# Kernel tuning notes

Hardware: AMD Instinct MI355X
Metric: run time of the kernel (lower is better)

Reference implementation:

```python
"""Hybrid interleaved decoder trunk: 4 post-norm (DeepNorm) layers alternating RWKV-7 time mixing (layers 0, 2) and causal differential attention with a shared T5 relative-position bias (layers 1, 3). Every layer is followed by a gated MLP with a causal depthwise conv (width 3) on the gate branch.
Input  x: (BATCH, SEQ, D_MODEL) float32.
Output   : (BATCH, SEQ, D_MODEL) float32.
"""
import math
import jax, jax.numpy as jnp
from jax import lax

D_MODEL = 2048
BATCH = 2
SEQ = 8192
DEPTH = 4

N_MIXERS = 2
N_RWKV = (DEPTH + 1) // 2
N_DIFF = DEPTH // 2
RWKV_HEAD = 64
RWKV_HEADS = D_MODEL // RWKV_HEAD
LORA_DECAY = 96
LORA_AAA = 96
LORA_MV = 64
LORA_GATE = 128
GN_EPS = 64e-5
DIFF_QK = 128
DIFF_V = 256
DIFF_HEADS = D_MODEL // DIFF_V
Q_BLOCK = 128
REL_BUCKETS = 32
REL_MAX_EXACT = 16
REL_MAX_DIST = 128
D_FF = ((8 * D_MODEL // 3 + 127) // 128) * 128
CONV_W = 3
LN_EPS = 1e-5
ALPHA = (2 * DEPTH) ** 0.25
BETA = (8 * DEPTH) ** -0.25


def layer_norm(x, g, b):
    xf = x.astype(jnp.float32)
    mu = xf.mean(-1, keepdims=True)
    var = jnp.square(xf - mu).mean(-1, keepdims=True)
    return ((xf - mu) * lax.rsqrt(var + LN_EPS) * g + b).astype(x.dtype)


def token_shift(x):
    return jnp.pad(x, ((0, 0), (1, 0), (0, 0)))[:, :-1]


def wkv7_scan(r, decay, k, v, a_vec, b_vec):
    """RWKV-7 state recurrence. All inputs (B, T, H, N). State S: (B, H, N_v, N_k).
    S_t = S_{t-1} (diag(w_t) + a_t^T b_t) + v_t^T k_t ;  y_t = S_t r_t."""
    B, T, H, N = r.shape

    def step(S, inp):
        r_t, w_t, k_t, v_t, a_t, b_t = inp
        sa = jnp.einsum('bhij,bhj->bhi', S, a_t)
        S = S * w_t[:, :, None, :] + sa[..., None] * b_t[:, :, None, :] + v_t[..., None] * k_t[:, :, None, :]
        y = jnp.einsum('bhij,bhj->bhi', S, r_t)
        return S, y

    xs = tuple(jnp.moveaxis(t.astype(jnp.float32), 1, 0) for t in (r, decay, k, v, a_vec, b_vec))
    S0 = jnp.zeros((B, H, N, N), jnp.float32)
    _, y = lax.scan(step, S0, xs)
    return jnp.moveaxis(y, 0, 1)


def rwkv7_mix(x, v_first, vres, mu, w_rkv, w0, w1, w2, a0, a1, a2, g1, g2, k_k, k_a, r_k, lnx_g, lnx_b, w_o):
    B, T, D = x.shape
    H, N = RWKV_HEADS, RWKV_HEAD
    xx = token_shift(x) - x
    xr, xw, xk, xv, xa, xg = (x + xx * mu[i] for i in range(6))
    r = xr @ w_rkv[0]
    k = xk @ w_rkv[1]
    v = xv @ w_rkv[2]
    w = -jax.nn.softplus(-(w0 + jnp.tanh(xw @ w1) @ w2)) - 0.5
    if vres is None:
        v_first = v
    else:
        v0, v1, v2 = vres
        v = v + (v_first - v) * jax.nn.sigmoid(v0 + (xv @ v1) @ v2)
    a = jax.nn.sigmoid(a0 + (xa @ a1) @ a2)
    g = jax.nn.sigmoid(xg @ g1) @ g2
    kk = (k * k_k).reshape(B, T, H, N).astype(jnp.float32)
    kk = kk / jnp.maximum(jnp.sqrt(jnp.sum(kk * kk, -1, keepdims=True)), 1e-12)
    k = k * (1 + (a - 1) * k_a)
    r_h = r.reshape(B, T, H, N)
    k_h = k.reshape(B, T, H, N)
    v_h = v.reshape(B, T, H, N)
    a_h = a.reshape(B, T, H, N).astype(jnp.float32)
    decay = jnp.exp(-jnp.exp(w.astype(jnp.float32))).reshape(B, T, H, N)
    y = wkv7_scan(r_h, decay, k_h, v_h, -kk, kk * a_h)
    mean = y.mean(-1, keepdims=True)
    var = jnp.square(y - mean).mean(-1, keepdims=True)
    y = ((y - mean) * lax.rsqrt(var + GN_EPS)).reshape(B, T, D) * lnx_g + lnx_b
    bonus = jnp.sum(r_h * k_h * r_k, -1, keepdims=True) * v_h
    y = (y + bonus.reshape(B, T, D)).astype(x.dtype)
    return (y * g) @ w_o, v_first


def rel_bucket(dist):
    n = jnp.maximum(dist, 0)
    large = REL_MAX_EXACT + (jnp.log(jnp.maximum(n, 1).astype(jnp.float32) / REL_MAX_EXACT)
                             / math.log(REL_MAX_DIST / REL_MAX_EXACT)
                             * (REL_BUCKETS - REL_MAX_EXACT)).astype(jnp.int32)
    large = jnp.minimum(large, REL_BUCKETS - 1)
    return jnp.where(n < REL_MAX_EXACT, n, large)


def diff_attn_mix(x, w_qkv, lam, subln_g, w_o, rel_bias, lambda_init):
    B, T, D = x.shape
    H = DIFF_HEADS
    q, k, v = jnp.split(x @ w_qkv, 3, axis=-1)
    q = q.reshape(B, T, H, 2, DIFF_QK) * (DIFF_QK ** -0.5)
    k = k.reshape(B, T, H, 2, DIFF_QK)
    v = v.reshape(B, T, H, DIFF_V)
    lamf = lam.astype(jnp.float32)
    lam_full = jnp.exp(jnp.sum(lamf[0] * lamf[1])) - jnp.exp(jnp.sum(lamf[2] * lamf[3])) + lambda_init
    k_pos = jnp.arange(T)
    n_blk = T // Q_BLOCK

    def block(i):
        start = i * Q_BLOCK
        q_blk = lax.dynamic_slice_in_dim(q, start, Q_BLOCK, axis=1)
        s = jnp.einsum('bqhcd,bkhcd->bhcqk', q_blk, k).astype(jnp.float32)
        dist = (start + jnp.arange(Q_BLOCK))[:, None] - k_pos[None, :]
        bias = jnp.transpose(rel_bias[rel_bucket(dist)], (2, 0, 1))
        s = s + bias[None, :, None].astype(jnp.float32)
        s = jnp.where(dist >= 0, s, -1e30)
        p = jax.nn.softmax(s, axis=-1)
        attn = p[:, :, 0] - lam_full * p[:, :, 1]
        return jnp.einsum('bhqk,bkhd->bqhd', attn.astype(v.dtype), v)

    o = lax.map(block, jnp.arange(n_blk))
    o = jnp.moveaxis(o, 0, 1).reshape(B, T, H, DIFF_V).astype(jnp.float32)
    o = o * lax.rsqrt(jnp.mean(o * o, -1, keepdims=True) + LN_EPS) * subln_g * (1.0 - lambda_init)
    return o.reshape(B, T, D).astype(x.dtype) @ w_o


def conv_glu(x, w_up, conv_w, conv_b, w_down):
    T = x.shape[1]
    u, g = jnp.split(x @ w_up, 2, axis=-1)
    gp = jnp.pad(g, ((0, 0), (CONV_W - 1, 0), (0, 0)))
    gc = conv_b
    for j in range(CONV_W):
        gc = gc + gp[:, j:j + T] * conv_w[j]
    return (u * jax.nn.gelu(gc)) @ w_down


def setup_inputs(seed: int = 0) -> dict:
    key = jax.random.key(seed)
    ks = iter(jax.random.split(key, 40))
    nrm = lambda shape, s: jax.random.normal(next(ks), shape, jnp.float32) * s
    D, H, N, F = D_MODEL, RWKV_HEADS, RWKV_HEAD, D_FF
    nv = max(N_RWKV - 1, 1)
    ramp = (jnp.arange(D, dtype=jnp.float32) / (D - 1)) ** 0.85
    return {
        "x": nrm((BATCH, SEQ, D), 1.0),
        "ln_g": 1.0 + nrm((DEPTH, 2, D), 0.05),
        "ln_b": nrm((DEPTH, 2, D), 0.02),
        "rw_mu": jax.random.uniform(next(ks), (N_RWKV, 6, D), jnp.float32),
        "rw_w_rkv": nrm((N_RWKV, 3, D, D), D ** -0.5),
        "rw_w0": -6.0 + 5.0 * ramp[None] + nrm((N_RWKV, D), 0.1),
        "rw_w1": nrm((N_RWKV, D, LORA_DECAY), D ** -0.5),
        "rw_w2": nrm((N_RWKV, LORA_DECAY, D), 0.1 * LORA_DECAY ** -0.5),
        "rw_a0": nrm((N_RWKV, D), 0.1),
        "rw_a1": nrm((N_RWKV, D, LORA_AAA), D ** -0.5),
        "rw_a2": nrm((N_RWKV, LORA_AAA, D), 0.3 * LORA_AAA ** -0.5),
        "rw_v0": nrm((nv, D), 0.1),
        "rw_v1": nrm((nv, D, LORA_MV), D ** -0.5),
        "rw_v2": nrm((nv, LORA_MV, D), 0.3 * LORA_MV ** -0.5),
        "rw_g1": nrm((N_RWKV, D, LORA_GATE), D ** -0.5),
        "rw_g2": nrm((N_RWKV, LORA_GATE, D), LORA_GATE ** -0.5),
        "rw_k_k": 0.85 + nrm((N_RWKV, D), 0.05),
        "rw_k_a": 1.0 + nrm((N_RWKV, D), 0.05),
        "rw_r_k": nrm((N_RWKV, H, N), 0.1),
        "rw_lnx_g": 1.0 + nrm((N_RWKV, D), 0.05),
        "rw_lnx_b": nrm((N_RWKV, D), 0.02),
        "rw_w_o": nrm((N_RWKV, D, D), BETA * D ** -0.5),
        "da_w_qkv": nrm((N_DIFF, D, 3 * D), D ** -0.5),
        "da_lam": nrm((N_DIFF, 4, DIFF_QK), 0.1),
        "da_subln_g": 1.0 + nrm((N_DIFF, DIFF_V), 0.05),
        "da_w_o": nrm((N_DIFF, D, D), BETA * D ** -0.5),
        "rel_bias": nrm((REL_BUCKETS, DIFF_HEADS), 0.5),
        "ff_w_up": nrm((DEPTH, D, 2 * F), D ** -0.5),
        "ff_conv_w": nrm((DEPTH, CONV_W, F), CONV_W ** -0.5),
        "ff_conv_b": nrm((DEPTH, F), 0.02),
        "ff_w_down": nrm((DEPTH, F, D), BETA * F ** -0.5),
    }


def reference(x, ln_g, ln_b, rw_mu, rw_w_rkv, rw_w0, rw_w1, rw_w2, rw_a0, rw_a1, rw_a2,
              rw_v0, rw_v1, rw_v2, rw_g1, rw_g2, rw_k_k, rw_k_a, rw_r_k, rw_lnx_g, rw_lnx_b, rw_w_o,
              da_w_qkv, da_lam, da_subln_g, da_w_o, rel_bias,
              ff_w_up, ff_conv_w, ff_conv_b, ff_w_down):
    v_first = None
    for i in range(DEPTH):
        j = i // N_MIXERS
        if i % N_MIXERS == 0:
            vres = None if j == 0 else (rw_v0[j - 1], rw_v1[j - 1], rw_v2[j - 1])
            h, v_first = rwkv7_mix(x, v_first, vres, rw_mu[j], rw_w_rkv[j], rw_w0[j], rw_w1[j], rw_w2[j],
                                   rw_a0[j], rw_a1[j], rw_a2[j], rw_g1[j], rw_g2[j], rw_k_k[j], rw_k_a[j],
                                   rw_r_k[j], rw_lnx_g[j], rw_lnx_b[j], rw_w_o[j])
        else:
            lambda_init = 0.8 - 0.6 * math.exp(-0.3 * i)
            h = diff_attn_mix(x, da_w_qkv[j], da_lam[j], da_subln_g[j], da_w_o[j], rel_bias, lambda_init)
        x = layer_norm(ALPHA * x + h, ln_g[i, 0], ln_b[i, 0])
        x = layer_norm(ALPHA * x + conv_glu(x, ff_w_up[i], ff_conv_w[i], ff_conv_b[i], ff_w_down[i]),
                       ln_g[i, 1], ln_b[i, 1])
    return x
```

## Files before the change

kernel.hip:

```cpp
#include <hip/hip_runtime.h>
#include <hip/hip_cooperative_groups.h>
#include <cstdio>
namespace cg = cooperative_groups;

#define LAS __attribute__((address_space(3)))
#define GAS __attribute__((address_space(1)))
typedef _Float16 h16;
typedef _Float16 h16x8 __attribute__((ext_vector_type(8)));
typedef _Float16 h16x4 __attribute__((ext_vector_type(4)));
typedef float f32x4 __attribute__((ext_vector_type(4)));
typedef float f32x2 __attribute__((ext_vector_type(2)));
typedef float f32x16 __attribute__((ext_vector_type(16)));
typedef unsigned u32x4 __attribute__((ext_vector_type(4)));

constexpr int MTOK = 16384, DM = 2048, SEQ = 8192, FF = 5504, LDC1 = 7168;
constexpr float ALPHA = 1.681792830507429f;
constexpr float LOG2E = 1.4426950408889634f;
constexpr float QSCALE = 0.08838834764831845f * LOG2E;
constexpr int LDS_BYTES = 157696;
#define PROBE_MASK 0x0000

constexpr size_t W_B1 = 0, W_B2 = 29360128, W_WO = 33554432, W_UP = 41943040, W_DN = 87031808;
constexpr size_t WS_W16 = 0, WS_X = 117440512, WS_PRE = WS_X + 134217728, WS_XH = WS_PRE + 134217728, WS_VF = WS_XH + 67108864,
                 WS_R1 = WS_VF + 67108864, WS_R2 = WS_R1 + 402653184, WS_Y = WS_R2 + 234881024, WS_BAR = WS_Y + 134217728, WS_END = WS_BAR + 16384;
// ... 326 lines not shown
                        const float g = acc[ai][1][m][n][e];
                        r1[n][e] = dpp_f<0x121>(g); r2[n][e] = dpp_f<0x122>(g);
                        const float g1 = fr >= 1 ? r1[n][e] : p1[n][e], g2 = fr >= 2 ? r2[n][e] : p2[n][e];
                        const float gc = bb[n][e] + g2 * w0[n][e] + g1 * w1[n][e] + g * w2[n][e];
                        o[n][e] = gelu_mul(acc[ai][0][m][n][e], gc);
                    }
                if (m > 0 || fr >= 2) *(u32x4*)(ACT + (size_t)row * FF + f0) = pack8(o[0], o[1]);
                if (m == 0 && fr < 2) { h16* sp = SIDE + ((size_t)(row >> 6) * 4 + 2 + fr) * (2 * FF) + f0;
                    *(u32x4*)sp = pack8(acc[ai][0][m][0], acc[ai][0][m][1]); *(u32x4*)(sp + FF) = pack8(acc[ai][1][m][0], acc[ai][1][m][1]); }
                if (m == 3 && fr >= 14) { h16* sp = SIDE + ((size_t)(row >> 6) * 4 + (fr - 14)) * (2 * FF) + FF + f0;
                    *(u32x4*)sp = pack8(acc[ai][1][m][0], acc[ai][1][m][1]); }
#pragma unroll
                for (int n = 0; n < 2; ++n) { p1[n] = r1[n]; p2[n] = r2[n]; }
            }
        }
    }
};
__device__ __forceinline__ void convfix_phase(const h16* SIDE, h16* ACT, const float* cw, const float* cb) {
    constexpr int NCG = FF / 8, NT = 256 * 2 * NCG;
    for (int task = obid() * 512 + otid(); task < NT; task += gridDim.x * 512) {
        const int cgi = task % NCG, j = (task / NCG) & 1, gidx = task / (2 * NCG), f = cgi * 8;
        const bool first = (gidx & 127) == 0;
        const h16* cur = SIDE + ((size_t)gidx * 4 + 2 + j) * (2 * FF) + f;
        const h16x8 uh = *(const h16x8*)cur, g0h = *(const h16x8*)(cur + FF);
        h16x8 g1h = {}, g2h = {};
        if (j == 0) { if (!first) { g1h = *(const h16x8*)(SIDE + ((size_t)(gidx - 1) * 4 + 1) * (2 * FF) + FF + f); g2h = *(const h16x8*)(SIDE + ((size_t)(gidx - 1) * 4 + 0) * (2 * FF) + FF + f); } }
        else { g1h = *(const h16x8*)(SIDE + ((size_t)gidx * 4 + 2) * (2 * FF) + FF + f); if (!first) g2h = *(const h16x8*)(SIDE + ((size_t)(gidx - 1) * 4 + 1) * (2 * FF) + FF + f); }
        h16x8 o;
#pragma unroll
        for (int e = 0; e < 8; ++e) {
            const float gc = cb[f + e] + (float)g2h[e] * cw[f + e] + (float)g1h[e] * cw[FF + f + e] + (float)g0h[e] * cw[2 * FF + f + e];
            o[e] = (h16)gelu_mul((float)uh[e], gc);
        }
        *(h16x8*)(ACT + ((size_t)gidx * 64 + j) * FF + f) = o;
    }
}
struct EpiQKV {
    static constexpr bool PERM = true;
    h16* Qb; h16* Kb; h16* Vt;
    __device__ __forceinline__ void operator()(const f32x4 (&acc)[2][2][4][2], const Unit& u, int wr, int wc, int fr, int fq) const {
        const int row0 = u.pm * 256 + wr * 64 + fr; const int part = u.pn >> 3; const int colt = (u.pn & 7) * 256 + wc * 32 + 8 * fq;
#pragma unroll
        for (int ai = 0; ai < 2; ++ai)
#pragma unroll
            for (int m = 0; m < 4; ++m) { const int row = row0 + ai * 128 + m * 16;
#pragma unroll
                for (int bj = 0; bj < 2; ++bj) { const int c = colt + bj * 128;
                    if (part == 0) *(u32x4*)(Qb + (size_t)row * DM + c) = pack8(acc[ai][bj][m][0] * QSCALE, acc[ai][bj][m][1] * QSCALE);
                    else if (part == 1) *(u32x4*)(Kb + (size_t)row * DM + c) = pack8(acc[ai][bj][m][0], acc[ai][bj][m][1]);
                    else {
                        const int b = row >> 13, t = row & 8191, hd = c >> 8, dv = c & 255;
                        const int pos = (t & ~12) | ((t & 4) << 1) | ((t & 8) >> 1);
                        h16* vp = Vt + ((size_t)((b * 8 + hd) * 256 + dv)) * SEQ + pos;
#pragma unroll
                        for (int j = 0; j < 4; ++j) { vp[(size_t)j * SEQ] = (h16)acc[ai][bj][m][0][j]; vp[(size_t)(4 + j) * SEQ] = (h16)acc[ai][bj][m][1][j]; }
                    } } }
    }
};

__device__ __forceinline__ void cvt_job(LAS unsigned char* lds, const float* src, int Ks, int Ns, h16* dst, int Kd, int Nd, int remap = 0) {
    LAS h16* tile = (LAS h16*)lds;
    const int tid = otid(), tk = Kd >> 6, tn = Nd >> 6;
    for (int t = obid(); t < tk * tn; t += gridDim.x) {
        const int k0 = (t % tk) * 64, n0 = (t / tk) * 64;
#pragma unroll
        for (int i = 0; i < 2; ++i) {
            const int idx = tid + 512 * i, kr = idx >> 4, nc = (idx & 15) * 4, k = k0 + kr, n = n0 + nc;
            f32x4 v = (f32x4){0.f, 0.f, 0.f, 0.f};
            if (k < Ks && n < Ns) v = *(const f32x4*)(src + (size_t)k * Ns + n);
            tile[kr * 66 + nc + 0] = (h16)v[0]; tile[kr * 66 + nc + 1] = (h16)v[1]; tile[kr * 66 + nc + 2] = (h16)v[2]; tile[kr * 66 + nc + 3] = (h16)v[3];
        }
        __syncthreads();
        { const int n = tid >> 3, kg = tid & 7; h16x8 o;
#pragma unroll
          for (int e = 0; e < 8; ++e) o[e] = tile[(kg * 8 + e) * 66 + n];
          const int no = n0 + n;
          const int nd = remap == 0 ? no : (remap == 1 ? (no < FF ? (no >> 7) * 256 + (no & 127) : ((no - FF) >> 7) * 256 + 128 + ((no - FF) & 127))
                                                      : ((no & ~255) | ((no & 32) << 2) | ((no & 192) >> 1) | (no & 31)));
          *(h16x8*)(dst + (size_t)nd * Kd + k0 + kg * 8) = o; }
        __syncthreads();
    }
}
__device__ __forceinline__ void cvt_layer(LAS unsigned char* lds, const Params& p, int layer) {
    h16* W = (h16*)(p.ws + ((layer & 1) ? WS_X : WS_W16));
    const int j = layer >> 1;
    if ((layer & 1) == 0) {
        h16* B1 = (h16*)((char*)W + W_B1); h16* B2 = (h16*)((char*)W + W_B2);
        for (int i = 0; i < 3; ++i) cvt_job(lds, p.in[4] + ((size_t)j * 3 + i) * DM * DM, DM, DM, B1 + (size_t)i * DM * DM, DM, DM);
        cvt_job(lds, p.in[6] + (size_t)j * DM * 96, DM, 96, B1 + (size_t)6144 * DM, DM, 256);
        cvt_job(lds, p.in[9] + (size_t)j * DM * 96, DM, 96, B1 + (size_t)6400 * DM, DM, 256);
        cvt_job(lds, p.in[14] + (size_t)j * DM * 128, DM, 128, B1 + (size_t)6656 * DM, DM, 256);
        cvt_job(lds, p.in[7] + (size_t)j * 96 * DM, 96, DM, B2, 256, DM);
        cvt_job(lds, p.in[10] + (size_t)j * 96 * DM, 96, DM, B2 + (size_t)2048 * 256, 256, DM, 2);
        cvt_job(lds, p.in[15] + (size_t)j * 128 * DM, 128, DM, B2 + (size_t)4096 * 256, 256, DM);
        if (j > 0) {
            cvt_job(lds, p.in[12] + (size_t)(j - 1) * DM * 64, DM, 64, B1 + (size_t)6912 * DM, DM, 256);
            cvt_job(lds, p.in[13] + (size_t)(j - 1) * 64 * DM, 64, DM, B2 + (size_t)6144 * 256, 256, DM);
        }
        cvt_job(lds, p.in[21] + (size_t)j * DM * DM, DM, DM, (h16*)((char*)W + W_WO), DM, DM);
    } else {
        cvt_job(lds, p.in[22] + (size_t)j * DM * 6144, DM, 6144, (h16*)((char*)W + W_B1), DM, 6144);
        cvt_job(lds, p.in[25] + (size_t)j * DM * DM, DM, DM, (h16*)((char*)W + W_WO), DM, DM);
    }
    cvt_job(lds, p.in[27] + (size_t)layer * DM * 2 * FF, DM, 2 * FF, (h16*)((char*)W + W_UP), DM, 2 * FF, 1);
    cvt_job(lds, p.in[30] + (size_t)layer * FF * DM, FF, DM, (h16*)((char*)W + W_DN), FF, DM);
}

template <bool LN>
__device__ __forceinline__ void ln_row(const void* src, size_t row, int lane, const float* g, const float* bt, f32x4 (&v)[8]) {
    if (LN) {
        const h16x4* sp = (const h16x4*)((const h16*)src + row * DM);
#pragma unroll
        for (int i = 0; i < 8; ++i) { const h16x4 t = sp[i * 64 + lane]; v[i] = (f32x4){(float)t[0], (float)t[1], (float)t[2], (float)t[3]}; }
        float s = 0.f;
#pragma unroll
        for (int i = 0; i < 8; ++i) s += (v[i][0] + v[i][1]) + (v[i][2] + v[i][3]);
        const float mean = wave_sum(s) * (1.0f / DM);
        float q = 0.f;
#pragma unroll
        for (int i = 0; i < 8; ++i) { v[i] = v[i] - mean; q += (v[i][0] * v[i][0] + v[i][1] * v[i][1]) + (v[i][2] * v[i][2] + v[i][3] * v[i][3]); }
        const float rstd = rsqrtf(wave_sum(q) * (1.0f / DM) + 1e-5f);
#pragma unroll
        for (int i = 0; i < 8; ++i) { const f32x4 gg = ((const f32x4*)g)[i * 64 + lane], bb = ((const f32x4*)bt)[i * 64 + lane]; v[i] = v[i] * rstd * gg + bb; }
    } else {
        const f32x4* sp = (const f32x4*)((const float*)src + row * DM);
#pragma unroll
        for (int i = 0; i < 8; ++i) v[i] = sp[i * 64 + lane];
    }
}
__device__ __forceinline__ void ln_load16(const void* src, size_t row, int lane, h16x4 (&t)[8]) {
    const h16x4* sp = (const h16x4*)((const h16*)src + row * DM);
#pragma unroll
    for (int i = 0; i < 8; ++i) t[i] = sp[i * 64 + lane];
}
__device__ __forceinline__ void ln_apply16(const h16x4 (&t)[8], int lane, const float* g, const float* bt, f32x4 (&v)[8]) {
#pragma unroll
    for (int i = 0; i < 8; ++i) v[i] = (f32x4){(float)t[i][0], (float)t[i][1], (float)t[i][2], (float)t[i][3]};
    float s = 0.f;
#pragma unroll
    for (int i = 0; i < 8; ++i) s += (v[i][0] + v[i][1]) + (v[i][2] + v[i][3]);
    const float mean = wave_sum(s) * (1.0f / DM);
    float q = 0.f;
#pragma unroll
    for (int i = 0; i < 8; ++i) { v[i] = v[i] - mean; q += (v[i][0] * v[i][0] + v[i][1] * v[i][1]) + (v[i][2] * v[i][2] + v[i][3] * v[i][3]); }
    const float rstd = rsqrtf(wave_sum(q) * (1.0f / DM) + 1e-5f);
#pragma unroll
    for (int i = 0; i < 8; ++i) { const f32x4 gg = ((const f32x4*)g)[i * 64 + lane], bb = ((const f32x4*)bt)[i * 64 + lane]; v[i] = v[i] * rstd * gg + bb; }
}
template <bool LN>
__device__ __forceinline__ void ln_phase(const void* src, const float* g, const float* bt, float* xout, h16* xh, const float* mu, h16* mix) {
    const int lane = otid() & 63, gw = obid() * 8 + (otid() >> 6), GW = gridDim.x * 8;
    for (int ch = gw; ch < MTOK / 8; ch += GW) {
        const size_t t0 = (size_t)ch * 8;
        f32x4 prev[8], cur[8];
        if (mix) {
            if ((t0 & (SEQ - 1)) == 0) {
#pragma unroll
                for (int i = 0; i < 8; ++i) prev[i] = (f32x4){0.f, 0.f, 0.f, 0.f};
            } else ln_row<LN>(src, t0 - 1, lane, g, bt, prev);
        }
        h16x4 raw[8], rawn[8];
        if (LN) ln_load16(src, t0, lane, raw);
#pragma unroll 1
        for (int r = 0; r < 8; ++r) {
            const size_t row = t0 + r;
            asm volatile("" ::: "memory");
            if (LN) {
                ln_load16(src, t0 + (r < 7 ? r + 1 : 7), lane, rawn);
                ln_apply16(raw, lane, g, bt, cur);
#pragma unroll
                for (int i = 0; i < 8; ++i) raw[i] = rawn[i];
            } else ln_row<LN>(src, row, lane, g, bt, cur);
            if (xout) {
#pragma unroll
                for (int i = 0; i < 8; ++i) ((f32x4*)(xout + row * DM))[i * 64 + lane] = cur[i];
            }
            if (xh) {
#pragma unroll
                for (int i = 0; i < 8; ++i) { h16x4 o = {(h16)cur[i][0], (h16)cur[i][1], (h16)cur[i][2], (h16)cur[i][3]}; ((h16x4*)(xh + row * DM))[i * 64 + lane] = o; }
            }
            if (mix) {
#pragma unroll
                for (int i = 0; i < 8; ++i) {
                    asm volatile("" ::: "memory");
                    const f32x4 xx = prev[i] - cur[i];
#pragma unroll
                    for (int k = 0; k < 6; ++k) {
                        const f32x4 m4 = ((const f32x4*)(mu + (size_t)k * DM))[i * 64 + lane];
                        const f32x4 o4 = cur[i] + xx * m4;
                        h16x4 o = {(h16)o4[0], (h16)o4[1], (h16)o4[2], (h16)o4[3]};
                        ((h16x4*)(mix + ((size_t)k * MTOK + row) * DM))[i * 64 + lane] = o;
                    }
                    prev[i] = cur[i];
                }
            }
        }
    }
}

__device__ __forceinline__ void prep_phase(h16* C1, h16* Ab, h16* AA, h16* VF, const float* k_k, const float* k_a, bool first) {
    const int lane = otid() & 63, gw = obid() * 8 + (otid() >> 6), GW = gridDim.x * 8;
    for (int row = gw; row < MTOK; row += GW) {
#pragma unroll
        for (int i = 0; i < 8; ++i) {
            const int c = i * 256 + lane * 4;
            h16x4* kp = (h16x4*)(C1 + (size_t)row * LDC1 + 2048 + c);
            h16x4* ap = (h16x4*)(Ab + (size_t)row * DM + c);
            const h16x4 kh = *kp, ah = *ap;
            const f32x4 kkw = *(const f32x4*)(k_k + c), kaw = *(const f32x4*)(k_a + c);
            f32x4 k, a, kk;
#pragma unroll
            for (int e = 0; e < 4; ++e) { k[e] = (float)kh[e]; a[e] = (float)ah[e]; kk[e] = k[e] * kkw[e]; }
            float ss = (kk[0] * kk[0] + kk[1] * kk[1]) + (kk[2] * kk[2] + kk[3] * kk[3]);
            ss = grp16_sum(ss);
            const float inv = 1.0f / fmaxf(sqrtf(ss), 1e-12f);
            h16x4 ko, aao, bbo;
#pragma unroll
            for (int e = 0; e < 4; ++e) { const float kn = kk[e] * inv; ko[e] = (h16)(k[e] * (1.0f + (a[e] - 1.0f) * kaw[e])); aao[e] = (h16)(-kn); bbo[e] = (h16)(kn * a[e]); }
            *kp = ko; *ap = bbo; *(h16x4*)(AA + (size_t)row * DM + c) = aao;
            if (first) *(h16x4*)(VF + (size_t)row * DM + c) = *(const h16x4*)(C1 + (size_t)row * LDC1 + 4096 + c);
        }
    }
}

__device__ __forceinline__ void scan_phase(LAS unsigned char* lds, const h16* C1, const h16* DEC, const h16* AA, const h16* BB, float* Y,
                                           const float* sQKV, const float* sWO, const float* sUP, const float* sDN, char* Wn) {
    constexpr int CH = 32, NCH = SEQ / CH, BUF = 18976;
    LAS float* L = (LAS float*)lds;
    const int tid = otid(), wid = tid >> 6, lane = tid & 63;
    for (int item = obid(); item < 256; item += gridDim.x) {
        const int b = item >> 7, h = (item >> 2) & 31, q = item & 3;
        const size_t row0 = (size_t)b * SEQ;
        __syncthreads();
        if (wid >= 4) {
            const int lt = tid - 256, s = lt >> 3, e8 = lt & 7;
            struct StReg { h16x8 r8, k8, a8, b8, v8, d8; };
            auto gload = [&](int c) -> StReg {
                StReg R;
                const size_t row = row0 + (size_t)c * CH + s;
                R.r8 = *(const h16x8*)(C1 + row * LDC1 + h * 64 + e8 * 8);
                R.k8 = *(const h16x8*)(C1 + row * LDC1 + 2048 + h * 64 + e8 * 8);
                { const int tn = c * CH + s + 1; const size_t rown = row0 + (size_t)(tn < SEQ ? tn : SEQ - 1);
                  R.a8 = *(const h16x8*)(AA + rown * DM + h * 64 + e8 * 8); }
                R.b8 = *(const h16x8*)(BB + row * DM + h * 64 + e8 * 8);
                R.d8 = *(const h16x8*)(DEC + row * DM + h * 64 + e8 * 8);
                R.v8 = (h16x8){};
                if (lt < 64) R.v8 = *(const h16x8*)(C1 + (row0 + (size_t)c * CH + (lt >> 1)) * LDC1 + 4096 + h * 64 + q * 16 + (lt & 1) * 8);
                return R;
            };
            auto lwrite = [&](const StReg& R, int bufi) {
                LAS float* Bf = L + bufi * BUF;
                LAS float* dst = Bf + s * 64 + e8 * 8;
                *(LAS f32x4*)(dst + 0 * 2048) = (f32x4){(float)R.r8[0], (float)R.r8[1], (float)R.r8[2], (float)R.r8[3]}; *(LAS f32x4*)(dst + 0 * 2048 + 4) = (f32x4){(float)R.r8[4], (float)R.r8[5], (float)R.r8[6], (float)R.r8[7]};
                *(LAS f32x4*)(dst + 1 * 2048) = (f32x4){__expf(-(float)R.d8[0]), __expf(-(float)R.d8[1]), __expf(-(float)R.d8[2]), __expf(-(float)R.d8[3])};
                *(LAS f32x4*)(dst + 1 * 2048 + 4) = (f32x4){__expf(-(float)R.d8[4]), __expf(-(float)R.d8[5]), __expf(-(float)R.d8[6]), __expf(-(float)R.d8[7])};
                *(LAS f32x4*)(dst + 2 * 2048) = (f32x4){(float)R.k8[0], (float)R.k8[1], (float)R.k8[2], (float)R.k8[3]}; *(LAS f32x4*)(dst + 2 * 2048 + 4) = (f32x4){(float)R.k8[4], (float)R.k8[5], (float)R.k8[6], (float)R.k8[7]};
                *(LAS f32x4*)(dst + 3 * 2048) = (f32x4){(float)R.a8[0], (float)R.a8[1], (float)R.a8[2], (float)R.a8[3]}; *(LAS f32x4*)(dst + 3 * 2048 + 4) = (f32x4){(float)R.a8[4], (float)R.a8[5], (float)R.a8[6], (float)R.a8[7]};
                *(LAS f32x4*)(dst + 4 * 2048) = (f32x4){(float)R.b8[0], (float)R.b8[1], (float)R.b8[2], (float)R.b8[3]}; *(LAS f32x4*)(dst + 4 * 2048 + 4) = (f32x4){(float)R.b8[4], (float)R.b8[5], (float)R.b8[6], (float)R.b8[7]};
                { float cp = 0.f;
#pragma unroll
                  for (int e = 0; e < 8; ++e) cp += (float)R.b8[e] * (float)R.a8[e];
                  cp += __shfl_xor(cp, 1); cp += __shfl_xor(cp, 2); cp += __shfl_xor(cp, 4);
                  if (e8 == 0) Bf[18944 + s] = cp; }
                if (lt < 64) { LAS float* vd = Bf + 10240 + (lt >> 1) * 16 + (lt & 1) * 8;
                    *(LAS f32x4*)vd = (f32x4){(float)R.v8[0], (float)R.v8[1], (float)R.v8[2], (float)R.v8[3]}; *(LAS f32x4*)(vd + 4) = (f32x4){(float)R.v8[4], (float)R.v8[5], (float)R.v8[6], (float)R.v8[7]}; }
            };
            auto yout = [&](int c, int bufi) {
#pragma unroll
                for (int o2 = 0; o2 < 2; ++o2) {
                    const int o = lt + 256 * o2, ys = o >> 4, yr = o & 15;
                    LAS float* yp = L + bufi * BUF + 10752 + o * 16;
                    f32x4 acc4 = *(LAS f32x4*)(yp + (((0 + (o >> 2)) & 3) << 2));
#pragma unroll
                    for (int i = 1; i < 4; ++i) acc4 += *(LAS f32x4*)(yp + (((i + (o >> 2)) & 3) << 2));
                    Y[(row0 + (size_t)c * CH + ys) * DM + h * 64 + q * 16 + yr] = (acc4[0] + acc4[1]) + (acc4[2] + acc4[3]);
                }
            };
            const int lw = (lt >> 6), wgl = item * 4 + lw;
            LAS h16* ctile = (LAS h16*)(lds + 2 * BUF * 4) + lw * 512;
            auto cvt_small = [&](int tix) {
                constexpr int T0 = 128 * 192, T1 = 128 * 64, T2 = 128 * 344, T3 = 344 * 64;
                if (tix >= T0 + T1 + T2 + T3) return;
                const float* src; h16* dst; int Ks, Ns, rm = 0, t = tix;
                if (t < T0) { src = sQKV; dst = (h16*)(Wn + W_B1); Ks = DM; Ns = 6144; }
                else if (t < T0 + T1) { t -= T0; src = sWO; dst = (h16*)(Wn + W_WO); Ks = DM; Ns = DM; }
                else if (t < T0 + T1 + T2) { t -= T0 + T1; src = sUP; dst = (h16*)(Wn + W_UP); Ks = DM; Ns = 2 * FF; rm = 1; }
                else { t -= T0 + T1 + T2; src = sDN; dst = (h16*)(Wn + W_DN); Ks = FF; Ns = DM; }
                const int tk = Ks >> 4, k0 = (t % tk) * 16, n0 = (t / tk) * 32;
                const int ln = lt & 63, kr = ln >> 3, nc = (ln & 7) * 4;
                const f32x4 v0 = *(const f32x4*)(src + (size_t)(k0 + kr) * Ns + n0 + nc), v1 = *(const f32x4*)(src + (size_t)(k0 + kr + 8) * Ns + n0 + nc);
#pragma unroll
                for (int e = 0; e < 4; ++e) { ctile[(nc + e) * 16 + kr] = (h16)v0[e]; ctile[(nc + e) * 16 + kr + 8] = (h16)v1[e]; }
                asm volatile("s_waitcnt lgkmcnt(0)" ::: "memory");
                const int n = ln & 31, hf = ln >> 5, no = n0 + n;
                const h16x8 o = *(LAS h16x8*)(ctile + n * 16 + hf * 8);
                const int nd = rm == 0 ? no : (no < FF ? (no >> 7) * 256 + (no & 127) : ((no - FF) >> 7) * 256 + 128 + ((no - FF) & 127));
                *(h16x8*)(dst + (size_t)nd * Ks + k0 + hf * 8) = o;
                asm volatile("s_waitcnt lgkmcnt(0)" ::: "memory");
            };
            { const StReg R0 = gload(0); lwrite(R0, 0); }
            StReg RA = gload(1);
            __syncthreads();
            for (int c = 0; c < NCH; ++c) {
                StReg RB = RA;
                if (c + 2 < NCH) RB = gload(c + 2);
                if (c + 1 < NCH) lwrite(RA, (c + 1) & 1);
                if (c > 0) yout(c - 1, (c - 1) & 1);
                if (Wn && (c & 1) == 0) cvt_small(wgl + 1024 * (c >> 1));
                __syncthreads();
                RA = RB;
            }
            yout(NCH - 1, (NCH - 1) & 1);
        } else {
            const int jg = lane & 15, rl = wid * 4 + (lane >> 4);
            f32x2 Sa = (f32x2){0.f, 0.f}, Sb = (f32x2){0.f, 0.f};
            float sa = 0.f;
            __syncthreads();
            for (int c = 0; c < NCH; ++c) {
                LAS float* Bf = L + (c & 1) * BUF;
                LAS float* vec = Bf + jg * 4;
                f32x4 r4 = *(LAS f32x4*)(vec + 0 * 2048), w4 = *(LAS f32x4*)(vec + 1 * 2048), k4 = *(LAS f32x4*)(vec + 2 * 2048), a4 = *(LAS f32x4*)(vec + 3 * 2048), b4 = *(LAS f32x4*)(vec + 4 * 2048);
                float v = Bf[10240 + rl], cn = Bf[18944];
#pragma unroll 1
                for (int s0 = 0; s0 < CH; s0 += 8) {
                    float yv[8];
#pragma unroll
                    for (int u = 0; u < 8; ++u) {
                        const int s = s0 + u, sn = (s + 1 < CH) ? s + 1 : CH - 1;
                        const f32x4 r4n = *(LAS f32x4*)(vec + 0 * 2048 + sn * 64), w4n = *(LAS f32x4*)(vec + 1 * 2048 + sn * 64), k4n = *(LAS f32x4*)(vec + 2 * 2048 + sn * 64),
                                    a4n = *(LAS f32x4*)(vec + 3 * 2048 + sn * 64), b4n = *(LAS f32x4*)(vec + 4 * 2048 + sn * 64);
                        const float vn = Bf[10240 + sn * 16 + rl], cnn = Bf[18944 + sn];
                        const f32x2 aL = {a4[0], a4[1]}, aH = {a4[2], a4[3]}, wL = {w4[0], w4[1]}, wH = {w4[2], w4[3]}, kL = {k4[0], k4[1]}, kH = {k4[2], k4[3]},
                                    bL = {b4[0], b4[1]}, bH = {b4[2], b4[3]}, rL = {r4[0], r4[1]}, rH = {r4[2], r4[3]};
                        const f32x2 uL = Sa * wL + kL * v, uH = Sb * wH + kH * v;
                        const f32x2 dz = uL * aL + uH * aH;
                        const float z = row16_sum(dz[0] + dz[1]);
                        Sa = bL * sa + uL; Sb = bH * sa + uH;
                        const f32x2 dr = Sa * rL + Sb * rH;
                        yv[u] = dr[0] + dr[1];
                        sa = z + cn * sa;
                        r4 = r4n; w4 = w4n; k4 = k4n; a4 = a4n; b4 = b4n; v = vn; cn = cnn;
                    }
#pragma unroll
                    for (int u = 0; u < 8; ++u) Bf[10752 + ((s0 + u) * 16 + rl) * 16 + jg] = yv[u];
                }
                __syncthreads();
            }
        }
    }
}

__device__ __forceinline__ void gn_phase(const float* Y, const h16* C1, const h16* Gb, h16* YG, const float* r_k, const float* lnx_g, const float* lnx_b, h16* VFw) {
    const int lane = otid() & 63, gw = obid() * 8 + (otid() >> 6), GW = gridDim.x * 8;
    for (int row = gw; row < MTOK; row += GW) {
#pragma unroll
        for (int i = 0; i < 8; ++i) {
            const int c = i * 256 + lane * 4;
            const f32x4 y = *(const f32x4*)(Y + (size_t)row * DM + c);
            const h16x4 rh = *(const h16x4*)(C1 + (size_t)row * LDC1 + c), kh = *(const h16x4*)(C1 + (size_t)row * LDC1 + 2048 + c), vh = *(const h16x4*)(C1 + (size_t)row * LDC1 + 4096 + c);
            const h16x4 gh = *(const h16x4*)(Gb + (size_t)row * DM + c);
            const f32x4 rk = *(const f32x4*)(r_k + c), lg = *(const f32x4*)(lnx_g + c), lb = *(const f32x4*)(lnx_b + c);
            float s = (y[0] + y[1]) + (y[2] + y[3]);
            const float mean = grp16_sum(s) * (1.0f / 64.0f);
            const f32x4 d = y - mean;
            float qv = (d[0] * d[0] + d[1] * d[1]) + (d[2] * d[2] + d[3] * d[3]);
            const float rstd = rsqrtf(grp16_sum(qv) * (1.0f / 64.0f) + 64e-5f);
            float bs = 0.f;
#pragma unroll
            for (int e = 0; e < 4; ++e) bs += (float)rh[e] * (float)kh[e] * rk[e];
            bs = grp16_sum(bs);
            h16x4 o;
#pragma unroll
            for (int e = 0; e < 4; ++e) o[e] = (h16)((d[e] * rstd * lg[e] + lb[e] + bs * (float)vh[e]) * (float)gh[e]);
            *(h16x4*)(YG + (size_t)row * DM + c) = o;
            if (VFw) *(h16x4*)(VFw + (size_t)row * DM + c) = vh;
        }
    }
}

__device__ __forceinline__ void convglu_phase(const h16* U, h16* ACT, const float* cw, const float* cb) {
    constexpr int NCG = FF / 8, RC = 16, NT = (MTOK / RC) * NCG;
    for (int task = obid() * 512 + otid(); task < NT; task += gridDim.x * 512) {
        const int cgi = task % NCG, rc = task / NCG, f = cgi * 8, m0 = rc * RC;
        float w0[8], w1[8], w2[8], bb[8], g1[8], g2[8];
#pragma unroll
        for (int e = 0; e < 8; ++e) { w0[e] = cw[f + e]; w1[e] = cw[FF + f + e]; w2[e] = cw[2 * FF + f + e]; bb[e] = cb[f + e]; g1[e] = 0.f; g2[e] = 0.f; }
        if ((m0 & (SEQ - 1)) != 0) {
            const h16x8 a = *(const h16x8*)(U + (size_t)(m0 - 1) * (2 * FF) + FF + f), c2 = *(const h16x8*)(U + (size_t)(m0 - 2) * (2 * FF) + FF + f);
#pragma unroll
            for (int e = 0; e < 8; ++e) { g1[e] = (float)a[e]; g2[e] = (float)c2[e]; }
        }
        for (int r = 0; r < RC; ++r) {
            const size_t m = (size_t)(m0 + r);
            const h16x8 uh = *(const h16x8*)(U + m * (2 * FF) + f), gh = *(const h16x8*)(U + m * (2 * FF) + FF + f);
            h16x8 o;
// ... 219 lines not shown
            else XB_SPIN(xb_ld(&bar[XB_TOPGEN]) == tg, bar);
            __builtin_amdgcn_fence(__ATOMIC_ACQUIRE, "agent");
            xb_add(&bar[XB_XGEN(b.x)], 1u);
            asm volatile("s_waitcnt vmcnt(0)" ::: "memory");
        } else {
            XB_SPIN(xb_ld(&bar[XB_XGEN(b.x)]) == gen, bar);
            __builtin_amdgcn_fence(__ATOMIC_ACQUIRE, "agent");
            asm volatile("s_waitcnt vmcnt(0)" ::: "memory");
        }
    }
    __syncthreads();
}


__device__ __forceinline__ void gbar(unsigned* ctr, unsigned target) {
    asm volatile("s_waitcnt vmcnt(0)" ::: "memory");
    __syncthreads();
    if (threadIdx.x == 0) {
        __builtin_amdgcn_fence(__ATOMIC_RELEASE, "agent");
        asm volatile("s_waitcnt vmcnt(0)" ::: "memory");
        __hip_atomic_fetch_add(ctr, 1u, __ATOMIC_RELAXED, __HIP_MEMORY_SCOPE_AGENT);
        while (__hip_atomic_load(ctr, __ATOMIC_RELAXED, __HIP_MEMORY_SCOPE_AGENT) < target) __builtin_amdgcn_s_sleep(1);
        __builtin_amdgcn_fence(__ATOMIC_ACQUIRE, "agent");
        asm volatile("s_waitcnt vmcnt(0)" ::: "memory");
    }
    __syncthreads();
}

#ifndef ONLY_GI
#define ENG(k) true
#else
#define ENG(k) ((k) == ONLY_GI)
#endif
#ifndef ONLY_KIND
#define EN(k) true
#else
#define EN(k) ((k) == ONLY_KIND)
#endif
__global__ void __launch_bounds__(512, 2) fwd_megakernel(Params p) {
    extern __shared__ __attribute__((aligned(16))) unsigned char shm[];
    LAS unsigned char* lds = (LAS unsigned char*)shm;
    cg::grid_group grid = cg::this_grid();
    unsigned char* ws = p.ws;
    h16* PRE = (h16*)(ws + WS_PRE); h16* XH = (h16*)(ws + WS_XH); h16* VF = (h16*)(ws + WS_VF);
    unsigned char* R1 = ws + WS_R1; unsigned char* R2 = ws + WS_R2; float* Y = (float*)(ws + WS_Y);
    h16* MIX = (h16*)R1; h16* SIDE = (h16*)R1; h16* AO = (h16*)R1;
    h16* DEC = (h16*)(R1 + R1_DEC); h16* Ab = (h16*)(R1 + R1_A); h16* Gb = (h16*)(R1 + R1_G); h16* AA = (h16*)(R1 + R1_AA); h16* YG = (h16*)(R1 + R1_YG);
    h16* C1 = (h16*)R2; h16* ACT = (h16*)R2; h16* Qb = (h16*)R2; h16* Kb = Qb + (size_t)MTOK * DM; h16* Vt = Kb + (size_t)MTOK * DM;

    volatile LAS unsigned* xst = (volatile LAS unsigned*)(lds + LDS_BYTES - 16);
    if (threadIdx.x == 0) { xst[0] = 0u; xst[1] = 0u; }
    __syncthreads();
    const XcdBarrier xb = xcd_barrier_post((unsigned*)(ws + WS_BAR), xst);
    for (int ph = p.ph_lo; ph < p.ph_hi; ++ph) {
        int layer, kind;
        if (ph < 11) { layer = 0; kind = (int)((0xDCBA9854210ull >> (4 * ph)) & 15ull); }
        else if (ph < 19) { layer = 1; kind = (int)((0xDCBA9876ull >> (4 * (ph - 11))) & 15ull); }
        else if (ph < 29) { layer = 2; kind = (int)((0xDCBA985421ull >> (4 * (ph - 19))) & 15ull); }
        else { layer = 3; kind = (int)((0xDCBA9876ull >> (4 * (ph - 29))) & 15ull); }
        const int j = layer >> 1;
        const char* W = (const char*)(ws + ((layer & 1) ? WS_X : WS_W16));
        const h16* wB1 = (const h16*)(W + W_B1); const h16* wB2 = (const h16*)(W + W_B2); const h16* wWO = (const h16*)(W + W_WO);
        const h16* wUP = (const h16*)(W + W_UP); const h16* wDN = (const h16*)(W + W_DN);
        const int nrep = ((PROBE_MASK >> kind) & 1) ? 2 : 1;
        for (int rep = 0; rep < nrep; ++rep)
        switch (kind) {
        case 0: if (EN(0)) {
            cvt_layer(lds, p, 0);
            ln_phase<false>(p.in[0], nullptr, nullptr, nullptr, XH, p.in[3], MIX);
        } break;
        case 1: if (EN(1)) {
            AMapMix am{(const char*)MIX}; EpiG1 e{C1};
            pg8::gemm_phase(lds, am, DM, wB1, DM, MTOK, j == 0 ? 6912 : 7168, DM, e);
        } break;
        case 2: if (EN(2)) {
            const float* w0 = p.in[5] + (size_t)j * DM; const float* a0 = p.in[8] + (size_t)j * DM; const float* v0 = p.in[11] + (size_t)(j > 0 ? j - 1 : 0) * DM;
            int k2 = 256; asm volatile("" : "+s"(k2));
            if (ENG(0)) { AMapOne am{(const char*)(C1 + 6144)}; EpiG2<0> e{DEC, Ab, Gb, C1, VF, w0, a0, v0, AA, p.in[16] + (size_t)j * DM, p.in[17] + (size_t)j * DM}; pg8::gemm_phase(lds, am, LDC1, wB2, 256, MTOK, DM, k2, e); }
            if (ENG(1)) { AMapOne am{(const char*)(C1 + 6400)}; EpiG2<1> e{DEC, Ab, Gb, C1, VF, w0, a0, v0, AA, p.in[16] + (size_t)j * DM, p.in[17] + (size_t)j * DM}; pg8::gemm_phase(lds, am, LDC1, wB2 + (size_t)2048 * 256, 256, MTOK, DM, k2, e); }
            if (ENG(2)) { AMapOne am{(const char*)(C1 + 6656)}; EpiG2<2> e{DEC, Ab, Gb, C1, VF, w0, a0, v0, AA, p.in[16] + (size_t)j * DM, p.in[17] + (size_t)j * DM}; pg8::gemm_phase(lds, am, LDC1, wB2 + (size_t)4096 * 256, 256, MTOK, DM, k2, e); }
            if (ENG(3) && j > 0) { AMapOne am{(const char*)(C1 + 6912)}; EpiG2<3> e{DEC, Ab, Gb, C1, VF, w0, a0, v0, AA, p.in[16] + (size_t)j * DM, p.in[17] + (size_t)j * DM}; pg8::gemm_phase(lds, am, LDC1, wB2 + (size_t)6144 * 256, 256, MTOK, DM, k2, e); }
        } break;
        case 3: if (EN(3)) prep_phase(C1, Ab, AA, VF, p.in[16] + (size_t)j * DM, p.in[17] + (size_t)j * DM, j == 0); break;
        case 4: if (EN(4)) scan_phase(lds, C1, DEC, AA, Ab, Y, p.in[22] + (size_t)j * DM * 6144, p.in[25] + (size_t)j * DM * DM, p.in[27] + (size_t)(layer + 1) * DM * 2 * FF, p.in[30] + (size_t)(layer + 1) * FF * DM, (char*)(ws + WS_X)); break;
        case 5: if (EN(5)) gn_phase(Y, C1, Gb, YG, p.in[18] + (size_t)j * DM, p.in[19] + (size_t)j * DM, p.in[20] + (size_t)j * DM, j == 0 ? VF : nullptr); break;
        case 6: if (EN(6)) {
            AMapOne am{(const char*)XH}; EpiQKV e{Qb, Kb, Vt};
            pg8::gemm_phase(lds, am, DM, wB1, DM, MTOK, 6144, DM, e);
        } break;
        case 7: if (EN(7)) {
            const float li = layer == 1 ? 0.35550906759096926f : 0.5560581861995943f;
            attn_phase(lds, Qb, Kb, Vt, AO, p.in[26], p.in[23] + (size_t)j * 512, p.in[24] + (size_t)j * 256, li);
        } break;
        case 8: if (EN(8)) {
            AMapOne am{(const char*)((layer & 1) ? AO : YG)}; EpiRes e{XH, PRE};
            pg8::gemm_phase(lds, am, DM, wWO, DM, MTOK, DM, DM, e);
        } break;
        case 9: case 13: if (EN(9)) {
            const int sub = kind == 9 ? 0 : 1;
            const float* g = p.in[1] + (size_t)(layer * 2 + sub) * DM; const float* bt = p.in[2] + (size_t)(layer * 2 + sub) * DM;
            float* xo = nullptr; h16* xh = XH; const float* mu = nullptr; h16* mx = nullptr;
            if (kind == 13) {
                if (layer == 3) { xo = p.out; xh = nullptr; }
                else {
                    if (layer == 1) cvt_layer(lds, p, layer + 1);
                    if (layer == 1) { mu = p.in[3] + (size_t)1 * 6 * DM; mx = MIX; }
                }
            }
            ln_phase<true>(PRE, g, bt, xo, xh, mu, mx);
        } break;
        case 10: if (EN(10)) {
            AMapOne am{(const char*)XH}; EpiUpConv e{ACT, SIDE, p.in[28] + (size_t)layer * 3 * FF, p.in[29] + (size_t)layer * FF};
            pg8::gemm_phase(lds, am, DM, wUP, DM, MTOK, 2 * FF, DM, e);
        } break;
        case 11: if (EN(11)) convfix_phase(SIDE, ACT, p.in[28] + (size_t)layer * 3 * FF, p.in[29] + (size_t)layer * FF); break;
        case 12: if (EN(12)) {
            AMapOne am{(const char*)ACT}; EpiRes e{XH, PRE};
            pg8::gemm_phase(lds, am, FF, wDN, FF, MTOK, DM, FF, e);
        } break;
        }
        if (ph + 1 < p.ph_hi) {
            if (ph == p.ph_lo) grid.sync();
            else xcd_barrier(xb);
        }
    }
}

constexpr int NPHASES = 37;

extern "C" void kernel_launch(void* const* d_in, const int* in_sizes, int n_in, void* d_out, int out_size, void* d_ws, size_t ws_size, hipStream_t stream) {
    static int grid_blocks = 0;
    if (!grid_blocks) {
        if (n_in != 31 || ws_size < WS_END) { fprintf(stderr, "kernel_launch: unexpected n_in %d / ws_size %zu (need %zu)\n", n_in, ws_size, (size_t)WS_END); grid_blocks = -1; return; }
        int dev = 0, cus = 0, per_cu = 0;
        hipGetDevice(&dev);
        hipDeviceGetAttribute(&cus, hipDeviceAttributeMultiprocessorCount, dev);
        if (hipFuncSetAttribute((const void*)fwd_megakernel, hipFuncAttributeMaxDynamicSharedMemorySize, LDS_BYTES) != hipSuccess) { fprintf(stderr, "kernel_launch: hipFuncSetAttribute failed\n"); grid_blocks = -1; return; }
        if (hipOccupancyMaxActiveBlocksPerMultiprocessor(&per_cu, (const void*)fwd_megakernel, 512, LDS_BYTES) != hipSuccess || per_cu < 1) { fprintf(stderr, "kernel_launch: occupancy query gave %d\n", per_cu); per_cu = 1; (void)hipGetLastError(); }
        grid_blocks = cus * per_cu;
        if (grid_blocks > 256) grid_blocks = 256;
    }
    if (grid_blocks < 0) return;
    Params p{};
    for (int i = 0; i < 31; ++i) p.in[i] = (const float*)d_in[i];
    p.out = (float*)d_out; p.ws = (unsigned char*)d_ws; p.ph_lo = 0; p.ph_hi = NPHASES;
    if (hipMemsetAsync((char*)d_ws + WS_BAR, 0, 16384, stream) != hipSuccess) { fprintf(stderr, "kernel_launch: memset failed\n"); return; }
    void* args[] = {&p};
    hipError_t e = hipLaunchCooperativeKernel((const void*)fwd_megakernel, dim3(grid_blocks), dim3(512), args, LDS_BYTES, stream);
    if (e != hipSuccess) fprintf(stderr, "cooperative launch failed: %s (grid %d)\n", hipGetErrorString(e), grid_blocks);
}
```

Before: 11.39 ms.

## Move current-layer FFN weight conversion into scan phase idle loader waves

For RWKV layers, the fp32-to-fp16 conversion of the current layer's FFN up/down weights moves out of the upfront cvt_layer step and into the scan phase, where loader waves already convert next-layer weights between chunks. The conversion is split into issue/finish halves so global loads overlap the chunk barrier, runs on every chunk instead of every other one, and the __syncthreads is replaced by an explicit lgkmcnt wait plus s_barrier. This hides the serialized conversion behind the latency-bound scan. The trade-off is more memory traffic and register pressure inside the scan loop, which could slow the recurrence.

After: 11.33 ms. No clear change (-0.5%).

```diff
diff --git a/kernel.hip b/kernel.hip
--- a/kernel.hip
+++ b/kernel.hip
@@ -432,6 +432,7 @@
     }
 }
 __device__ __forceinline__ void cvt_layer(LAS unsigned char* lds, const Params& p, int layer) {
+    const bool ffn_here = (layer & 1) != 0;
     h16* W = (h16*)(p.ws + ((layer & 1) ? WS_X : WS_W16));
     const int j = layer >> 1;
     if ((layer & 1) == 0) {
@@ -452,8 +453,10 @@
         cvt_job(lds, p.in[22] + (size_t)j * DM * 6144, DM, 6144, (h16*)((char*)W + W_B1), DM, 6144);
         cvt_job(lds, p.in[25] + (size_t)j * DM * DM, DM, DM, (h16*)((char*)W + W_WO), DM, DM);
     }
-    cvt_job(lds, p.in[27] + (size_t)layer * DM * 2 * FF, DM, 2 * FF, (h16*)((char*)W + W_UP), DM, 2 * FF, 1);
-    cvt_job(lds, p.in[30] + (size_t)layer * FF * DM, FF, DM, (h16*)((char*)W + W_DN), FF, DM);
+    if (ffn_here) {
+        cvt_job(lds, p.in[27] + (size_t)layer * DM * 2 * FF, DM, 2 * FF, (h16*)((char*)W + W_UP), DM, 2 * FF, 1);
+        cvt_job(lds, p.in[30] + (size_t)layer * FF * DM, FF, DM, (h16*)((char*)W + W_DN), FF, DM);
+    }
 }
 
 template <bool LN>
@@ -574,7 +577,7 @@
 }
 
 __device__ __forceinline__ void scan_phase(LAS unsigned char* lds, const h16* C1, const h16* DEC, const h16* AA, const h16* BB, float* Y,
-                                           const float* sQKV, const float* sWO, const float* sUP, const float* sDN, char* Wn) {
+                                           const float* sQKV, const float* sWO, const float* sUP, const float* sDN, char* Wn, const float* sUP0, const float* sDN0, char* Wc) {
     constexpr int CH = 32, NCH = SEQ / CH, BUF = 18976;
     LAS float* L = (LAS float*)lds;
     const int tid = otid(), wid = tid >> 6, lane = tid & 63;
@@ -628,24 +631,36 @@
             };
             const int lw = (lt >> 6), wgl = item * 4 + lw;
             LAS h16* ctile = (LAS h16*)(lds + 2 * BUF * 4) + lw * 512;
-            auto cvt_small = [&](int tix) {
+            f32x4 cv0 = (f32x4){0.f, 0.f, 0.f, 0.f}, cv1 = cv0; h16* cdst = nullptr;
+            auto cvt_issue = [&](int tix) {
                 constexpr int T0 = 128 * 192, T1 = 128 * 64, T2 = 128 * 344, T3 = 344 * 64;
-                if (tix >= T0 + T1 + T2 + T3) return;
+                cdst = nullptr;
+                if (tix >= T0 + T1 + 2 * (T2 + T3)) return;
                 const float* src; h16* dst; int Ks, Ns, rm = 0, t = tix;
-                if (t < T0) { src = sQKV; dst = (h16*)(Wn + W_B1); Ks = DM; Ns = 6144; }
+                if (t >= T0 + T1 + T2 + T3) {
+                    t -= T0 + T1 + T2 + T3;
+                    if (t < T2) { src = sUP0; dst = (h16*)(Wc + W_UP); Ks = DM; Ns = 2 * FF; rm = 1; }
+                    else { t -= T2; src = sDN0; dst = (h16*)(Wc + W_DN); Ks = FF; Ns = DM; }
+                }
+                else if (t < T0) { src = sQKV; dst = (h16*)(Wn + W_B1); Ks = DM; Ns = 6144; }
                 else if (t < T0 + T1) { t -= T0; src = sWO; dst = (h16*)(Wn + W_WO); Ks = DM; Ns = DM; }
                 else if (t < T0 + T1 + T2) { t -= T0 + T1; src = sUP; dst = (h16*)(Wn + W_UP); Ks = DM; Ns = 2 * FF; rm = 1; }
                 else { t -= T0 + T1 + T2; src = sDN; dst = (h16*)(Wn + W_DN); Ks = FF; Ns = DM; }
                 const int tk = Ks >> 4, k0 = (t % tk) * 16, n0 = (t / tk) * 32;
                 const int ln = lt & 63, kr = ln >> 3, nc = (ln & 7) * 4;
-                const f32x4 v0 = *(const f32x4*)(src + (size_t)(k0 + kr) * Ns + n0 + nc), v1 = *(const f32x4*)(src + (size_t)(k0 + kr + 8) * Ns + n0 + nc);
-#pragma unroll
-                for (int e = 0; e < 4; ++e) { ctile[(nc + e) * 16 + kr] = (h16)v0[e]; ctile[(nc + e) * 16 + kr + 8] = (h16)v1[e]; }
+                cv0 = *(const f32x4*)(src + (size_t)(k0 + kr) * Ns + n0 + nc); cv1 = *(const f32x4*)(src + (size_t)(k0 + kr + 8) * Ns + n0 + nc);
+                const int n = ln & 31, hf = ln >> 5, no = n0 + n;
+                const int nd = rm == 0 ? no : (no < FF ? (no >> 7) * 256 + (no & 127) : ((no - FF) >> 7) * 256 + 128 + ((no - FF) & 127));
+                cdst = dst + (size_t)nd * Ks + k0 + hf * 8;
+            };
+            auto cvt_finish = [&]() {
+                if (cdst == nullptr) return;
+                const int ln = lt & 63, kr = ln >> 3, nc = (ln & 7) * 4;
+#pragma unroll
+                for (int e = 0; e < 4; ++e) { ctile[(nc + e) * 16 + kr] = (h16)cv0[e]; ctile[(nc + e) * 16 + kr + 8] = (h16)cv1[e]; }
                 asm volatile("s_waitcnt lgkmcnt(0)" ::: "memory");
-                const int n = ln & 31, hf = ln >> 5, no = n0 + n;
-                const h16x8 o = *(LAS h16x8*)(ctile + n * 16 + hf * 8);
-                const int nd = rm == 0 ? no : (no < FF ? (no >> 7) * 256 + (no & 127) : ((no - FF) >> 7) * 256 + 128 + ((no - FF) & 127));
-                *(h16x8*)(dst + (size_t)nd * Ks + k0 + hf * 8) = o;
+                const h16x8 o = *(LAS h16x8*)(ctile + (ln & 31) * 16 + (ln >> 5) * 8);
+                *(h16x8*)cdst = o;
                 asm volatile("s_waitcnt lgkmcnt(0)" ::: "memory");
             };
             { const StReg R0 = gload(0); lwrite(R0, 0); }
@@ -656,11 +671,14 @@
                 if (c + 2 < NCH) RB = gload(c + 2);
                 if (c + 1 < NCH) lwrite(RA, (c + 1) & 1);
                 if (c > 0) yout(c - 1, (c - 1) & 1);
-                if (Wn && (c & 1) == 0) cvt_small(wgl + 1024 * (c >> 1));
-                __syncthreads();
+                if (Wn) { cvt_finish(); cvt_issue(wgl + 1024 * c); }
+                asm volatile("s_waitcnt lgkmcnt(0)" ::: "memory");
+                __builtin_amdgcn_s_barrier();
+                asm volatile("" ::: "memory");
                 RA = RB;
             }
             yout(NCH - 1, (NCH - 1) & 1);
+            if (Wn) cvt_finish();
         } else {
             const int jg = lane & 15, rl = wid * 4 + (lane >> 4);
             f32x2 Sa = (f32x2){0.f, 0.f}, Sb = (f32x2){0.f, 0.f};
@@ -1046,7 +1064,8 @@
             if (ENG(3) && j > 0) { AMapOne am{(const char*)(C1 + 6912)}; EpiG2<3> e{DEC, Ab, Gb, C1, VF, w0, a0, v0, AA, p.in[16] + (size_t)j * DM, p.in[17] + (size_t)j * DM}; pg8::gemm_phase(lds, am, LDC1, wB2 + (size_t)6144 * 256, 256, MTOK, DM, k2, e); }
         } break;
         case 3: if (EN(3)) prep_phase(C1, Ab, AA, VF, p.in[16] + (size_t)j * DM, p.in[17] + (size_t)j * DM, j == 0); break;
-        case 4: if (EN(4)) scan_phase(lds, C1, DEC, AA, Ab, Y, p.in[22] + (size_t)j * DM * 6144, p.in[25] + (size_t)j * DM * DM, p.in[27] + (size_t)(layer + 1) * DM * 2 * FF, p.in[30] + (size_t)(layer + 1) * FF * DM, (char*)(ws + WS_X)); break;
+        case 4: if (EN(4)) scan_phase(lds, C1, DEC, AA, Ab, Y, p.in[22] + (size_t)j * DM * 6144, p.in[25] + (size_t)j * DM * DM, p.in[27] + (size_t)(layer + 1) * DM * 2 * FF, p.in[30] + (size_t)(layer + 1) * FF * DM, (char*)(ws + WS_X),
+                                       p.in[27] + (size_t)layer * DM * 2 * FF, p.in[30] + (size_t)layer * FF * DM, (char*)(ws + WS_W16)); break;
         case 5: if (EN(5)) gn_phase(Y, C1, Gb, YG, p.in[18] + (size_t)j * DM, p.in[19] + (size_t)j * DM, p.in[20] + (size_t)j * DM, j == 0 ? VF : nullptr); break;
         case 6: if (EN(6)) {
             AMapOne am{(const char*)XH}; EpiQKV e{Qb, Kb, Vt};
```
